# Performance work log

Measured on AMD Instinct MI355X. Metric: run time of the kernel, lower is better.

Reference implementation:

```python
import math
import jax, jax.numpy as jnp
from jax import lax
import numpy as np

D_MODEL = 1024
BATCH = 4
SEQ = 4096
DEPTH = 2

GRID_W = 64
CTX_LEN = 256
N_MOD = 9
D_FF = 2816
EPS = 1e-6
ROPE_BASE = 10000.0
RET_WIDTH = D_MODEL // 2
RET_HEADS = 4
RET_HEAD_DIM = RET_WIDTH // RET_HEADS
RET_CHUNK = 128
S5_WIDTH = D_MODEL - RET_WIDTH
S5_GROUP = 16
S5_GROUPS = S5_WIDTH // S5_GROUP
S5_STATE = 64
S5_DT_MIN = 0.001
S5_DT_MAX = 0.1
AB_IN_WIDTH = 4 * RET_WIDTH + S5_WIDTH
NA_HEADS = 16
NA_HEAD_DIM = D_MODEL // NA_HEADS
NA_KH_MAX = 8
NA_KW = 16
NA_QBLOCK_W = 16
NA_KSPAN_W = 2 * NA_KW
NEG_INF = -1e30


def rms_norm(x, g):
    xf = x.astype(jnp.float32)
    y = xf * lax.rsqrt(jnp.mean(xf * xf, axis=-1, keepdims=True) + EPS)
    return (y * g.astype(jnp.float32)).astype(x.dtype)


def modulate(x, g, shift, scale):
    return rms_norm(x, g) * (1 + scale) + shift


def swiglu(h, w1, w2):
    a, b = jnp.split(h @ w1, 2, axis=-1)
    return (jax.nn.silu(a) * b) @ w2


def axial_rope(x, row, col):
    dh = x.shape[-1]
    half = dh // 2
    quarter = half // 2
    inv = ROPE_BASE ** (-jnp.arange(0, half, 2, dtype=jnp.float32) / half)

    def rot(xp, pos):
        ang = pos.astype(jnp.float32)[:, None] * inv[None, :]
        cos = jnp.cos(ang)[None, :, None, :].astype(x.dtype)
        sin = jnp.sin(ang)[None, :, None, :].astype(x.dtype)
        x1, x2 = xp[..., :quarter], xp[..., quarter:]
        return jnp.concatenate([x1 * cos - x2 * sin, x2 * cos + x1 * sin], axis=-1)

    return jnp.concatenate([rot(x[..., :half], row), rot(x[..., half:], col)], axis=-1)


def retention_scan(q, k, v, log_gamma, s0):
    B, H, L, dk = q.shape
    dv = v.shape[-1]
    C = RET_CHUNK
    N = L // C
    qc = q.reshape(B, H, N, C, dk)
    kc = k.reshape(B, H, N, C, dk)
    vc = v.reshape(B, H, N, C, dv)
    pos = jnp.arange(C, dtype=jnp.float32)
    lg = log_gamma[:, None]
    diff = pos[:, None] - pos[None, :]
    dmask = jnp.where(diff >= 0, jnp.exp(lg[:, :, None] * jnp.maximum(diff, 0.0)), 0.0)
    inner = jnp.einsum('bhnid,bhnjd->bhnij', qc, kc) * dmask[None, :, None]
    o_inner = jnp.einsum('bhnij,bhnje->bhnie', inner, vc)
    k_w = jnp.exp(lg * (C - 1 - pos))
    kv = jnp.einsum('bhnjd,bhnje->nbhde', kc * k_w[None, :, None, :, None], vc)
    chunk_decay = jnp.exp(log_gamma * C)[None, :, None, None]

    def step(s, kv_n):
        return chunk_decay * s + kv_n, s

    s_final, s_prev = lax.scan(step, s0, kv)
    q_w = jnp.exp(lg * (pos + 1.0))
    o_cross = jnp.einsum('bhnid,nbhde->bhnie', qc * q_w[None, :, None, :, None], s_prev)
    return (o_inner + o_cross).reshape(B, H, L, dv), s_final


def retention_mixer(q_l, k_l, v_l, g_l, q_c, k_c, v_c, g_c, decay_logit, row, col, need_ctx):
    def heads(t):
        return t.reshape(t.shape[0], t.shape[1], RET_HEADS, RET_HEAD_DIM)

    def tr(t):
        return jnp.swapaxes(t, 1, 2).astype(jnp.float32)

    kscale = RET_HEAD_DIM ** -0.5
    ql = tr(axial_rope(heads(q_l), row, col))
    kl = tr(axial_rope(heads(k_l), row, col) * kscale)
    vl = tr(heads(v_l))
    qc = tr(heads(q_c))
    kc = tr(heads(k_c) * kscale)
    vc = tr(heads(v_c))
    log_gamma = jax.nn.log_sigmoid(decay_logit.astype(jnp.float32))
    s0 = jnp.zeros((q_l.shape[0], RET_HEADS, RET_HEAD_DIM, RET_HEAD_DIM), jnp.float32)

    def flip(t):
        return jnp.flip(t, axis=2)

    oc_f, sc_f = retention_scan(qc, kc, vc, log_gamma[0], s0)
    oc_b, sc_b = retention_scan(flip(qc), flip(kc), flip(vc), log_gamma[1], s0)
    ol_f, _ = retention_scan(ql, kl, vl, log_gamma[0], sc_f)
    ol_b, _ = retention_scan(flip(ql), flip(kl), flip(vl), log_gamma[1], sc_b)

    def finish(o, g):
        o = o * lax.rsqrt(jnp.mean(o * o, axis=-1, keepdims=True) + EPS)
        Bo, Ho, Lo, do = o.shape
        o = jnp.swapaxes(o, 1, 2).reshape(Bo, Lo, Ho * do)
        return (o * jax.nn.silu(g.astype(jnp.float32))).astype(g.dtype)

    y_l = finish(ol_f + flip(ol_b), g_l)
    y_c = finish(oc_f + flip(oc_b), g_c) if need_ctx else None
    return y_l, y_c


def _ssm_combine(e1, e2):
    a1, b1 = e1
    a2, b2 = e2
    return a1 * a2, a2 * b1 + b2


def ssm_scan(lam_bar, bu):
    a = jnp.broadcast_to(lam_bar, bu.shape)
    _, xs = lax.associative_scan(_ssm_combine, (a, bu), axis=1)
    return xs


def s5_mixer(u_lat, u_ctx, lam_re, lam_im, log_dt, b_re, b_im, c_re, c_im, d_skip, glu_w, glu_b, need_ctx):
    B, L, _ = u_lat.shape
    Lc = u_ctx.shape[1]
    ul = u_lat.astype(jnp.float32).reshape(B, L, S5_GROUPS, S5_GROUP)
    uc = u_ctx.astype(jnp.float32).reshape(B, Lc, S5_GROUPS, S5_GROUP)
    dsk = d_skip.astype(jnp.float32).reshape(S5_GROUPS, S5_GROUP)
    ys_l = dsk * ul
    ys_c = dsk * uc
    for direction in range(2):
        lam = lax.complex(jnp.minimum(lam_re[direction].astype(jnp.float32), -1e-4),
                          lam_im[direction].astype(jnp.float32))
        dt = jnp.exp(log_dt[direction].astype(jnp.float32))[:, None]
        lam_bar = jnp.exp(lam * dt)
        b_bar = ((lam_bar - 1.0) / lam)[..., None] * lax.complex(
            b_re[direction].astype(jnp.float32), b_im[direction].astype(jnp.float32))
        c_mat = lax.complex(c_re[direction].astype(jnp.float32), c_im[direction].astype(jnp.float32))
        if direction == 0:
            order = lambda t: t
        else:
            order = lambda t: jnp.flip(t, axis=1)
        bu_c = jnp.einsum('gpk,blgk->blgp', b_bar, order(uc).astype(jnp.complex64))
        x_c = ssm_scan(lam_bar, bu_c)
        bu_l = jnp.einsum('gpk,blgk->blgp', b_bar, order(ul).astype(jnp.complex64))
        bu_l = bu_l.at[:, 0].add(lam_bar * x_c[:, -1])
        x_l = ssm_scan(lam_bar, bu_l)
        ys_l = ys_l + order(jnp.einsum('gkp,blgp->blgk', c_mat, x_l).real)
        if need_ctx:
            ys_c = ys_c + order(jnp.einsum('gkp,blgp->blgk', c_mat, x_c).real)

    def glu(y, Ly):
        y = jax.nn.gelu(y.reshape(B, Ly, S5_WIDTH))
        y = y * jax.nn.sigmoid(y @ glu_w.astype(jnp.float32) + glu_b.astype(jnp.float32))
        return y.astype(u_lat.dtype)

    y_l = glu(ys_l, L)
    y_c = glu(ys_c, Lc) if need_ctx else None
    return y_l, y_c


def ab_mixer(h_lat, h_ctx, w_in, w_out, decay_logit, lam_re, lam_im, log_dt, b_re, b_im,
             c_re, c_im, d_skip, glu_w, glu_b, row, col, need_ctx):
    cuts = [RET_WIDTH, 2 * RET_WIDTH, 3 * RET_WIDTH, 4 * RET_WIDTH]
    ql, kl, vl, gl, ul = jnp.split(h_lat @ w_in, cuts, axis=-1)
    qc, kc, vc, gc, uc = jnp.split(h_ctx @ w_in, cuts, axis=-1)
    r_l, r_c = retention_mixer(ql, kl, vl, gl, qc, kc, vc, gc, decay_logit, row, col, need_ctx)
    s_l, s_c = s5_mixer(ul, uc, lam_re, lam_im, log_dt, b_re, b_im, c_re, c_im, d_skip, glu_w, glu_b, need_ctx)
    y_l = jnp.concatenate([r_l, s_l], axis=-1) @ w_out
    y_c = (jnp.concatenate([r_c, s_c], axis=-1) @ w_out) if need_ctx else None
    return y_l, y_c


def na_mixer(h_lat, h_ctx, w_qkv, w_o, rpb, need_ctx):
    B, S, _ = h_lat.shape
    rows = S // GRID_W
    kh = min(NA_KH_MAX, rows)
    H, dh = NA_HEADS, NA_HEAD_DIM
    scale = dh ** -0.5
    q, k, v = jnp.split(h_lat @ w_qkv, 3, axis=-1)
    qc, kc, vc = jnp.split(h_ctx @ w_qkv, 3, axis=-1)
    q_g = q.reshape(B, rows, GRID_W, H, dh) * scale
    k_g = k.reshape(B, rows, GRID_W, H, dh)
    v_g = v.reshape(B, rows, GRID_W, H, dh)
    k_c = kc.reshape(B, -1, H, dh)
    v_c = vc.reshape(B, -1, H, dh)
    n_cb = GRID_W // NA_QBLOCK_W
    row_start = jnp.clip(jnp.arange(rows) - kh // 2, 0, rows - kh)
    qcol = np.arange(GRID_W).reshape(n_cb, NA_QBLOCK_W)
    kcol0 = np.clip(np.arange(n_cb) * NA_QBLOCK_W - NA_KW // 2, 0, GRID_W - NA_KSPAN_W)
    kcol = kcol0[:, None] + np.arange(NA_KSPAN_W)
    wstart = np.clip(qcol - NA_KW // 2, 0, GRID_W - NA_KW)
    kc3 = kcol[:, None, :]
    col_valid = jnp.asarray((kc3 >= wstart[..., None]) & (kc3 < wstart[..., None] + NA_KW))
    col_rel = np.clip(kc3 - qcol[..., None], -(NA_KW - 1), NA_KW - 1) + NA_KW - 1
    bias_cols = rpb.astype(jnp.float32)[:, :, col_rel]
    n_loc = kh * NA_KSPAN_W

    def row_block(args):
        r, r0, q_r = args
        k_rows = lax.dynamic_slice_in_dim(k_g, r0, kh, axis=1)
        v_rows = lax.dynamic_slice_in_dim(v_g, r0, kh, axis=1)
        k_blk = k_rows[:, :, kcol]
        v_blk = v_rows[:, :, kcol]
        qb = q_r.reshape(B, n_cb, NA_QBLOCK_W, H, dh)
        s_loc = jnp.einsum('bjqhd,bijlhd->bhjqil', qb, k_blk).astype(jnp.float32)
        rel_r = r0 + jnp.arange(kh) - r + NA_KH_MAX - 1
        bias = jnp.moveaxis(bias_cols[:, rel_r], 1, 3)
        s_loc = jnp.where(col_valid[:, :, None, :], s_loc + bias, NEG_INF)
        s_ctx = jnp.einsum('bjqhd,bkhd->bhjqk', qb, k_c).astype(jnp.float32)
        s = jnp.concatenate([s_loc.reshape(B, H, n_cb, NA_QBLOCK_W, n_loc), s_ctx], axis=-1)
        p = jax.nn.softmax(s, axis=-1).astype(v_g.dtype)
        p_loc = p[..., :n_loc].reshape(B, H, n_cb, NA_QBLOCK_W, kh, NA_KSPAN_W)
        p_ctx = p[..., n_loc:]
        o = (jnp.einsum('bhjqil,bijlhd->bjqhd', p_loc, v_blk)
             + jnp.einsum('bhjqk,bkhd->bjqhd', p_ctx, v_c))
        return o.reshape(B, GRID_W, H * dh)

    o = lax.map(row_block, (jnp.arange(rows), row_start, jnp.moveaxis(q_g, 1, 0)))
    y_l = jnp.moveaxis(o, 0, 1).reshape(B, S, H * dh) @ w_o
    y_c = None
    if need_ctx:
        q_cc = qc.reshape(B, -1, H, dh) * scale
        s = jnp.einsum('bqhd,bkhd->bhqk', q_cc, k_c).astype(jnp.float32)
# ... rest of the reference not shown
```

## Files before the change

kernel.hip:

```cpp
#include <hip/hip_runtime.h>
#include <hip/hip_cooperative_groups.h>
#include <cstdio>
#include <cstdint>
namespace cg = cooperative_groups;

constexpr int DM = 1024, NB = 4, SEQ = 4096, CTXL = 256, FF = 2816, NMOD = 9;
constexpr int ML = NB * SEQ, MC = NB * CTXL, MT = ML + MC;
constexpr int MODW = NMOD * DM;
constexpr float EPS = 1e-6f;

namespace pg8 {
#define PG8_LAS __attribute__((address_space(3)))
typedef unsigned short bf16_t;
typedef short bf16x8 __attribute__((ext_vector_type(8)));
typedef float f32x4 __attribute__((ext_vector_type(4)));
typedef unsigned u32x4 __attribute__((ext_vector_type(4)));
constexpr int BM = 256, BK = 64, HALF = 128, HTB = HALF * BK * 2  , STAGE_BYTES = 8 * HTB, NXCD = 8, WGM = 8;

__host__ __device__ __forceinline__ int lds_byte(int r, int c) { const int st = (r >> 4) * 2 + (c >> 5), rr = r & 15, cc = c & 31, ob = rr * 64 + cc * 2; return st * 1024 + (ob ^ (((ob >> 9) & 1) << 5)); }
__host__ __device__ __forceinline__ void stage_rc(int b, int& R, int& C) { const int st = b / 1024, sb = b % 1024, swz = sb ^ (((sb >> 9) & 1) << 5); R = (st >> 1) * 16 + swz / 64; C = (st & 1) * 32 + (swz % 64) / 2; }
__host__ __device__ __forceinline__ int perm32(int rho) { const int n = rho >> 4, i = rho & 15; return 8 * (i >> 2) + 4 * n + (i & 3); }

struct Unit { int pm, pn, k0, nt, split, which; };
struct Gemm { const bf16_t* A; const bf16_t* Bt; int M, N, K; const bf16_t* A2; const bf16_t* Bt2; };

struct StaticOrder {
    int nM, nN, nwg, G, c, ntk;
    __host__ __device__ void init(int M, int N, int G_, int c_, int K_ = 0) { nM = M / BM; nN = N / BM; nwg = nM * nN; G = G_; c = c_; ntk = K_ / BK; }
    __host__ __device__ bool next(int i, Unit& u) const {
        const long L = (long)i * G + c; if (L >= nwg) return false;
        int wgid = (int)L; { const int q = nwg / NXCD, r = nwg % NXCD, xcd = wgid % NXCD, off = wgid / NXCD; wgid = (xcd < r ? xcd * (q + 1) : r * (q + 1) + (xcd - r) * q) + off; }
        const int nig = WGM * nN, gid = wgid / nig, fm = gid * WGM, gsz = (nM - fm) < WGM ? (nM - fm) : WGM;
        u.pm = fm + ((wgid % nig) % gsz); u.pn = (wgid % nig) / gsz; u.k0 = 0; u.nt = ntk; u.split = 0; u.which = 0; return true;
    }
    __device__ __forceinline__ void a_ready(const Unit&) const {}
    __device__ __forceinline__ void done(const Unit&) const {}
};

struct SplitCtxOrder {
    StaticOrder lat; int nN, nsplit, ntp, npieces, G, c;
    __host__ __device__ void init(int MLAT, int MCTX, int N, int K, int G_, int c_, int nsplit_) { lat.init(MLAT, N, G_, c_, K); nN = N / BM; nsplit = nsplit_; ntp = (K / BK) / nsplit_; npieces = (MCTX / BM) * nN * nsplit_; G = G_; c = c_; }
    __host__ __device__ bool next(int i, Unit& u) const {
        const long L = (long)i * G + c;
        if (L < lat.nwg) return lat.next(i, u);
        const int q = (int)(L - lat.nwg); if (q >= npieces) return false;
        const int ks = q % nsplit, t = q / nsplit; u.pn = t % nN; u.pm = lat.nM + t / nN; u.k0 = ks * ntp; u.nt = ntp; u.split = 1; u.which = 0; return true;
    }
    __device__ __forceinline__ void a_ready(const Unit&) const {}
    __device__ __forceinline__ void done(const Unit&) const {}
};

struct QkVtOrder {
    int G, c, ntk; static constexpr int NLATQK = (ML / BM) * 8, NCTXK = (MC / BM) * 4, NVT = 4 * (MT / BM);
    __host__ __device__ void init(int K, int G_, int c_) { G = G_; c = c_; ntk = K / BK; }
    __host__ __device__ bool next(int i, Unit& u) const {
        long L = (long)i * G + c; if (L >= NLATQK + NCTXK + NVT) return false;
        u.k0 = 0; u.nt = ntk; u.split = 0;
        if (L < NLATQK) { u.which = 0; u.pm = (int)(L >> 3); u.pn = (int)(L & 7); return true; } L -= NLATQK;
        if (L < NVT) { u.which = 1; u.pm = (int)(L & 3); u.pn = (int)(L >> 2); return true; } L -= NVT;
        u.which = 0; u.pm = ML / BM + (int)(L >> 2); u.pn = 4 + (int)(L & 3); return true;
    }
    __device__ __forceinline__ void a_ready(const Unit&) const {}
    __device__ __forceinline__ void done(const Unit&) const {}
};

__device__ __forceinline__ unsigned cvt_pk_bf16(float lo, float hi) { unsigned r; asm volatile("v_cvt_pk_bf16_f32 %0, %1, %2" : "=v"(r) : "v"(lo), "v"(hi)); return r; }
__device__ __forceinline__ float bf_lo(unsigned w) { return __uint_as_float(w << 16); }
__device__ __forceinline__ float bf_hi(unsigned w) { return __uint_as_float(w & 0xffff0000u); }
__device__ __forceinline__ float fsilu(float a) { return a * __builtin_amdgcn_rcpf(1.0f + __expf(-a)); }
__device__ __forceinline__ float fsigmoid(float a) { return __builtin_amdgcn_rcpf(1.0f + __expf(-a)); }

struct EpiSwiglu {
    static constexpr bool PERM = true, AFTER_DRAIN = false;
    bf16_t* O; int ldo;
    __device__ __forceinline__ void operator()(const f32x4 (&acc)[2][2][4][2], const Unit& u, int wr, int wc, int fr, int fq) const {
        const int row0 = u.pm * BM + wr * 64 + fr, col0 = u.pn * HALF + wc * 32 + 8 * fq;
#pragma unroll
        for (int ai = 0; ai < 2; ++ai)
#pragma unroll
            for (int m = 0; m < 4; ++m) {
                bf16_t* rowp = O + (size_t)(row0 + ai * HALF + m * 16) * ldo + col0;
                float h[8];
#pragma unroll
                for (int n = 0; n < 2; ++n)
#pragma unroll
                    for (int i = 0; i < 4; ++i) { const float a = acc[ai][0][m][n][i], b = acc[ai][1][m][n][i]; h[4 * n + i] = fsilu(a) * b; }
                u32x4 w; w.x = cvt_pk_bf16(h[0], h[1]); w.y = cvt_pk_bf16(h[2], h[3]); w.z = cvt_pk_bf16(h[4], h[5]); w.w = cvt_pk_bf16(h[6], h[7]);
                *(u32x4*)rowp = w;
            }
    }
};

struct EpiResid {
    static constexpr bool PERM = false, AFTER_DRAIN = false;
    const float* rin_lat; const float* rin_ctx; float* rout_lat; float* rout_ctx; const float* gate; float* part; float gs;
    __device__ __forceinline__ void operator()(const f32x4 (&acc)[2][2][4][2], const Unit& u, int wr, int wc, int fr, int fq) const {
        const bool lat = u.pm < (ML / BM);
        const int bidx = lat ? (u.pm >> 4) : 4;
        const float* gp = gate + (size_t)bidx * MODW;
        const float* ri = lat ? rin_lat + (size_t)u.pm * BM * DM : rin_ctx + (size_t)(u.pm - ML / BM) * BM * DM;
        float* ro = lat ? rout_lat + (size_t)u.pm * BM * DM : rout_ctx + (size_t)(u.pm - ML / BM) * BM * DM;
        const int col0 = u.pn * BM + wc * 32 + 4 * fq;
        f32x4 gv[2][2];
#pragma unroll
        for (int bj = 0; bj < 2; ++bj)
#pragma unroll
            for (int n = 0; n < 2; ++n) gv[bj][n] = *(const f32x4*)(gp + col0 + bj * HALF + n * 16) * gs;
#pragma unroll
        for (int ai = 0; ai < 2; ++ai)
#pragma unroll
            for (int m = 0; m < 4; ++m) {
                const size_t off = (size_t)(ai * HALF + wr * 64 + m * 16 + fr) * DM + col0;
#pragma unroll
                for (int bj = 0; bj < 2; ++bj)
#pragma unroll
                    for (int n = 0; n < 2; ++n) {
                        if (u.split) { float* o = part + ((size_t)(u.k0 / u.nt) * MC + (size_t)(u.pm - ML / BM) * BM) * DM + off + bj * HALF + n * 16; *(f32x4*)o = gv[bj][n] * acc[ai][bj][m][n]; }
                        else { const f32x4 r = *(const f32x4*)(ri + off + bj * HALF + n * 16); *(f32x4*)(ro + off + bj * HALF + n * 16) = r + gv[bj][n] * acc[ai][bj][m][n]; } }
            }
    }
};

struct EpiWin {
    static constexpr bool PERM = true, AFTER_DRAIN = false;
// ... 298 lines not shown
    const float k = rintf(x * 0.6366197723675814f);
    float r = fmaf(k, -1.5703125f, x); r = fmaf(k, -4.837512969970703125e-4f, r); r = fmaf(k, -7.54978995489188216e-8f, r);
    const float r2 = r * r;
    float sp = 2.7557319e-6f; sp = fmaf(sp, r2, -1.9841270e-4f); sp = fmaf(sp, r2, 8.3333333e-3f); sp = fmaf(sp, r2, -1.6666667e-1f); sp = fmaf(sp * r2, r, r);
    float cp = -2.7557319e-7f; cp = fmaf(cp, r2, 2.4801587e-5f); cp = fmaf(cp, r2, -1.3888889e-3f); cp = fmaf(cp, r2, 4.1666667e-2f); cp = fmaf(cp, r2, -0.5f); cp = fmaf(cp, r2, 1.0f);
    const int q = ((int)k) & 3;
    s = (q == 0) ? sp : (q == 1) ? cp : (q == 2) ? -sp : -cp;
    c = (q == 0) ? cp : (q == 1) ? -sp : (q == 2) ? -cp : sp;
}
__device__ __forceinline__ float gelu_tanh(float v) {
    const float t = 0.7978845608028654f * (v + 0.044715f * v * v * v);
    const float e = __expf(2.0f * t);
    const float th = 1.0f - 2.0f * __builtin_amdgcn_rcpf(e + 1.0f);
    return 0.5f * v * (1.0f + th);
}

__device__ __forceinline__ int map_row(int kind, int n) {
    if (kind == 1) { const int j = n < FF ? n : n - FF; return 256 * (j >> 7) + (n < FF ? 0 : 128) + (j & 127); }
    if (kind == 2 && n < 1024) { const int tile = n >> 8, hh = (n >> 7) & 1, d = n & 127; return 256 * tile + 128 * ((d >> 5) & 1) + 64 * hh + 32 * (d >> 6) + (d & 31); }
    return n;
}
__device__ __forceinline__ void p0_transpose_item(const float* W, int K, int N, int kind, bf16* WT, LAS float* scr, int item, int lane) {
    const int nblk = N / 32, kb = item / nblk, nb = item % nblk, k0 = 64 * kb, n0 = 32 * nb;
    const int drow = map_row(kind, n0);
    float wv[32];
#pragma unroll
    for (int i = 0; i < 32; ++i) { const int kk = 2 * i + (lane >> 5); wv[i] = W[(size_t)(k0 + kk) * N + n0 + (lane & 31)]; }
#pragma unroll
    for (int i = 0; i < 32; ++i) { const int kk = 2 * i + (lane >> 5); scr[kk * 33 + (lane & 31)] = wv[i]; }
    asm volatile("s_waitcnt lgkmcnt(0)" ::: "memory");
    const int c = lane & 7;
#pragma unroll
    for (int j = 0; j < 4; ++j) { const int n = (lane >> 3) + 8 * j; const LAS float* s = scr + (8 * c) * 33 + n;
        v4u o; o.x = cvtpk(s[0 * 33], s[1 * 33]); o.y = cvtpk(s[2 * 33], s[3 * 33]); o.z = cvtpk(s[4 * 33], s[5 * 33]); o.w = cvtpk(s[6 * 33], s[7 * 33]);
        *(v4u*)(WT + (size_t)(drow + n) * K + k0 + 8 * c) = o; }
    asm volatile("s_waitcnt lgkmcnt(0)" ::: "memory");
}

struct WDesc { const float* W; bf16* dst; int K, N, kind, items; };
__device__ __forceinline__ WDesc wdesc(KArgs a, int mi) {
    WDesc d;
    if (mi < 4)       { d.W = a->in[I_W1] + (size_t)mi * DM * 2 * FF; d.dst = (bf16*)(a->ws + WS_W1) + (size_t)mi * 2 * FF * DM; d.K = DM; d.N = 2 * FF; d.kind = 1; }
    else if (mi < 8)  { d.W = a->in[I_W2] + (size_t)(mi - 4) * FF * DM; d.dst = (bf16*)(a->ws + WS_W2) + (size_t)(mi - 4) * DM * FF; d.K = FF; d.N = DM; d.kind = 0; }
    else if (mi == 8) { d.W = a->in[I_WIN]; d.dst = (bf16*)(a->ws + WS_WIN); d.K = DM; d.N = 2560; d.kind = 2; }
    else if (mi == 9) { d.W = a->in[I_WOUT]; d.dst = (bf16*)(a->ws + WS_WOUT); d.K = DM; d.N = DM; d.kind = 0; }
    else if (mi == 10){ d.W = a->in[I_GLUW]; d.dst = (bf16*)(a->ws + WS_GLU); d.K = 512; d.N = 512; d.kind = 0; }
    else if (mi == 11){ d.W = a->in[I_WQKV]; d.dst = (bf16*)(a->ws + WS_WQKV); d.K = DM; d.N = 3072; d.kind = 0; }
    else              { d.W = a->in[I_WO]; d.dst = (bf16*)(a->ws + WS_WO); d.K = DM; d.N = DM; d.kind = 0; }
    d.items = (d.K / 64) * (d.N / 32);
    return d;
}
constexpr int NWMAT = 13;

__device__ __forceinline__ void p0_prologue(KArgs a, LAS unsigned char* lds, int G) {
    const int tid = opaque_tid(), lane = tid & 63, wave = __builtin_amdgcn_readfirstlane(tid >> 6);
    {
        LAS float* sv = (LAS float*)lds;
        LAS float* red = (LAS float*)(lds + 32768);
        bool have = false;
        for (int it = blockIdx.x; it < 2 * (MODW / 64); it += G) {
            if (!have) {
                for (int i = tid; i < 5 * DM; i += NTHREADS) { const int b = i >> 10, k = i & 1023; const float v = b < 4 ? a->in[I_C][b * DM + k] : a->in[I_CCTX][k]; sv[k * 8 + b] = v / (1.0f + expf(-v)); }
                __syncthreads(); have = true;
            }
            const int layer = it / (MODW / 64), n = (it % (MODW / 64)) * 64 + lane;
            const float* wp = a->in[I_WMOD] + (size_t)layer * DM * MODW + n;
            float acc[5] = {0.f, 0.f, 0.f, 0.f, 0.f};
#pragma unroll 16
            for (int kk = 0; kk < 128; ++kk) { const int k = wave * 128 + kk; const float w = wp[(size_t)k * MODW];
                const f32x4 s0 = *(const LAS f32x4*)(sv + k * 8); const float s4 = sv[k * 8 + 4];
                acc[0] = fmaf(s0[0], w, acc[0]); acc[1] = fmaf(s0[1], w, acc[1]); acc[2] = fmaf(s0[2], w, acc[2]); acc[3] = fmaf(s0[3], w, acc[3]); acc[4] = fmaf(s4, w, acc[4]); }
#pragma unroll
            for (int b = 0; b < 5; ++b) red[(wave * 5 + b) * 64 + lane] = acc[b];
            __syncthreads();
            if (tid < 320) { const int b = tid >> 6, l = tid & 63, nn = (it % (MODW / 64)) * 64 + l; float s = a->in[I_BMOD][layer * MODW + nn];
#pragma unroll
                for (int w = 0; w < 8; ++w) s += red[(w * 5 + b) * 64 + l];
                ((float*)(a->ws + WS_MOD))[((size_t)layer * 5 + b) * MODW + nn] = s; }
            __syncthreads();
        }
        __syncthreads();
    }
    const int gtid = blockIdx.x * NTHREADS + tid, GT = G * NTHREADS;
    for (int i = gtid; i < MC * DM / 4; i += GT) ((f32x4*)(a->ws + WS_HCTX))[i] = ((const f32x4*)a->in[I_CTX])[i];
    for (int i = gtid; i < 64 * 32; i += GT) { const int pos = i >> 5, f = i & 31; const float inv = exp2f(-(float)f * (13.287712379549449f / 32.0f));
        float s, c; sincos_acc((float)pos * inv, s, c); ((f32x2*)(a->ws + WS_ROPE))[i] = (f32x2){c, s}; }
    for (int i = gtid; i < 2 * 32 * 64; i += GT) {
        const int p = i & 63, dg = i >> 6;
        const float lr = fminf(a->in[I_LAMRE][i], -1e-4f), li = a->in[I_LAMIM][i], dt = expf(a->in[I_LOGDT][dg]);
        float s, c; sincos_acc(li * dt, s, c); const float mg = expf(lr * dt); const float br = mg * c, bi = mg * s;
        ((f32x2*)(a->ws + WS_LB))[i] = (f32x2){br, bi};
        float s64, c64; sincos_acc(li * dt * 64.0f, s64, c64); const float m64 = expf(lr * dt * 64.0f);
        ((f32x2*)(a->ws + WS_LBT))[i] = (f32x2){m64 * c64, m64 * s64};
        const float nr = br - 1.0f, ni = bi, den = 1.0f / (lr * lr + li * li);
        const float cr = (nr * lr + ni * li) * den, ci = (ni * lr - nr * li) * den;
        for (int k = 0; k < 16; ++k) {
            const float bre = a->in[I_BRE][(size_t)i * 16 + k], bim = a->in[I_BIM][(size_t)i * 16 + k];
            ((bf16*)(a->ws + WS_BBM))[((size_t)dg * 128 + 2 * p) * 16 + k] = (bf16)f2bf(cr * bre - ci * bim);
            ((bf16*)(a->ws + WS_BBM))[((size_t)dg * 128 + 2 * p + 1) * 16 + k] = (bf16)f2bf(cr * bim + ci * bre);
            const float cre = a->in[I_CRE][((size_t)dg * 16 + k) * 64 + p], cim = a->in[I_CIM][((size_t)dg * 16 + k) * 64 + p];
            ((unsigned*)(a->ws + WS_CM))[((size_t)dg * 16 + k) * 64 + p] = cvtpk(cre, -cim);
        }
    }
    {
        LAS float* scr = (LAS float*)(lds + wave * 16384);
        const int gw = blockIdx.x * NWAVES + wave, NGW = G * NWAVES;
        int total = 0;
        for (int mi = 0; mi < NWMAT; ++mi) total += wdesc(a, mi).items;
        for (int it = gw; it < total; it += NGW) {
            int r = it;
            for (int mi = 0; mi < NWMAT; ++mi) { const WDesc d = wdesc(a, mi); if (r < d.items) { p0_transpose_item(d.W, d.K, d.N, d.kind, d.dst, scr, r, lane); break; } r -= d.items; }
        }
    }
}

__device__ __forceinline__ void norm_phase(const float* src_lat, const float* src_ctx, bf16* XN, const float* g, const float* mod  , int ishift, int nrows, int G, const float* part = nullptr, int npart = 0, float* hctx_rw = nullptr) {
    const int tid = opaque_tid(), lane = tid & 63, wave = __builtin_amdgcn_readfirstlane(tid >> 6);
    const int gw = blockIdx.x * NWAVES + wave, NGW = G * NWAVES;
    f32x4 gv[4];
#pragma unroll
    for (int j = 0; j < 4; ++j) gv[j] = *((const f32x4*)g + lane + 64 * j);
    for (int row = gw; row < nrows; row += NGW) {
        const float* xr = row < ML ? src_lat + (size_t)row * DM : src_ctx + (size_t)(row - ML) * DM;
        const int bidx = row < ML ? (row >> 12) : 4;
        const float* sh = mod + (size_t)bidx * MODW + ishift * DM; const float* sc = sh + DM;
        f32x4 v[4]; float s = 0.f;
#pragma unroll
        for (int j = 0; j < 4; ++j) v[j] = *((const f32x4*)xr + lane + 64 * j);
        if (npart > 0 && row >= ML) {
            for (int pp = 0; pp < npart; ++pp) { const float* pr = part + ((size_t)pp * MC + (row - ML)) * DM;
#pragma unroll
                for (int j = 0; j < 4; ++j) v[j] += *((const f32x4*)pr + lane + 64 * j); }
#pragma unroll
            for (int j = 0; j < 4; ++j) *((f32x4*)(hctx_rw + (size_t)(row - ML) * DM) + lane + 64 * j) = v[j];
        }
#pragma unroll
        for (int j = 0; j < 4; ++j) s += (v[j][0] * v[j][0] + v[j][1] * v[j][1]) + (v[j][2] * v[j][2] + v[j][3] * v[j][3]);
        const float rstd = rsqrtf(wave_sum(s) * (1.0f / DM) + EPS);
#pragma unroll
        for (int j = 0; j < 4; ++j) {
            const f32x4 shv = *((const f32x4*)sh + lane + 64 * j), scv = *((const f32x4*)sc + lane + 64 * j);
            const f32x4 y = v[j] * rstd * gv[j] * (scv + 1.0f) + shv;
            *((v2u*)(XN + (size_t)row * DM) + lane + 64 * j) = (v2u){cvtpk(y[0], y[1]), cvtpk(y[2], y[3])};
        }
    }
}
__device__ __forceinline__ void final_norm_phase(float* io, const float* g, int G) {
    const int tid = opaque_tid(), lane = tid & 63, wave = __builtin_amdgcn_readfirstlane(tid >> 6);
    const int gw = blockIdx.x * NWAVES + wave, NGW = G * NWAVES;
    f32x4 gv[4];
#pragma unroll
    for (int j = 0; j < 4; ++j) gv[j] = *((const f32x4*)g + lane + 64 * j);
    for (int row = gw; row < ML; row += NGW) {
        float* xr = io + (size_t)row * DM;
        f32x4 v[4]; float s = 0.f;
#pragma unroll
        for (int j = 0; j < 4; ++j) { v[j] = *((const f32x4*)xr + lane + 64 * j); s += (v[j][0] * v[j][0] + v[j][1] * v[j][1]) + (v[j][2] * v[j][2] + v[j][3] * v[j][3]); }
        const float rstd = rsqrtf(wave_sum(s) * (1.0f / DM) + EPS);
#pragma unroll
        for (int j = 0; j < 4; ++j) *((f32x4*)xr + lane + 64 * j) = v[j] * rstd * gv[j];
    }
}
// ... 305 lines not shown
#pragma unroll
    for (int dir = 0; dir < 2; ++dir) {
        const int dg = dir * 32 + g;
        const f32x2 lb = ((const f32x2*)(a->ws + WS_LB))[dg * 64 + p]; const f32x2 lrr = (f32x2){lb.x, lb.x}, lmi = (f32x2){-lb.y, lb.y};
        bf16x8 bbm[8];
#pragma unroll
        for (int j = 0; j < 8; ++j) { bbm[j] = (bf16x8){0, 0, 0, 0, 0, 0, 0, 0}; if (gq < 2) bbm[j] = *(const bf16x8*)((const bf16*)(a->ws + WS_BBM) + ((size_t)dg * 128 + 16 * j + fr) * 16 + 8 * gq); }
        bf16x8 cm[4];
#pragma unroll
        for (int ks = 0; ks < 4; ++ks) cm[ks] = *(const bf16x8*)((const bf16*)(a->ws + WS_CM) + (size_t)(dg * 16 + fr) * 128 + 32 * ks + 8 * gq);
        f32x2 xv = ((const f32x2*)(a->ws + WS_SF))[((size_t)((b * 32 + g) * 2 + dir) * 68 + c) * 64 + p];
#pragma unroll
        for (int half = 0; half < 2; ++half) {
            const int hs = dir ? 1 - half : half;
#pragma unroll
            for (int q = 0; q < 2; ++q) {
                const int tq = dir ? 1 - q : q;
                s5_bu_block(bbm, ub + (size_t)(32 * hs + 16 * tq) * 512, bu, fr, gq);
#define S5_XST(tl_) *(LAS unsigned*)(xs + (16 * tq + (tl_)) * 256 + (((p >> 2) ^ (tl_)) * 16) + (p & 3) * 4) = cvtpk(xv.x, xv.y);
                if (dir == 0) {
#pragma unroll
                    for (int tl = 0; tl < 16; ++tl) { const f32x2 bv = S5_BUREAD(tl); S5_UPD(bv) S5_XST(tl) }
                } else {
#pragma unroll
                    for (int tl = 15; tl >= 0; --tl) { const f32x2 bv = S5_BUREAD(tl); S5_UPD(bv) S5_XST(tl) }
                }
#undef S5_XST
                asm volatile("s_waitcnt lgkmcnt(0)" ::: "memory");
            }
#pragma unroll
            for (int th = 0; th < 2; ++th) {
                const int row = 16 * th + fr;
                f32x4 d = acc[2 * hs + th];
#pragma unroll
                for (int ks = 0; ks < 4; ++ks) { const bf16x8 xf = *(const LAS bf16x8*)(xs + row * 256 + (((4 * ks + gq) ^ (row & 15)) * 16)); d = MFMA16(cm[ks], xf, d); }
                acc[2 * hs + th] = d;
            }
            asm volatile("s_waitcnt lgkmcnt(0)" ::: "memory");
        }
    }
    const f32x4 dsk = *(const f32x4*)(a->in[I_S5D] + 16 * g + 4 * gq);
    bf16* YS = (bf16*)(a->ws + WS_YS);
#pragma unroll
    for (int T4 = 0; T4 < 4; ++T4) {
        const int t = 16 * T4 + fr; const v2u uw = *(const v2u*)((const bf16*)(a->ws + WS_U) + (size_t)(rowbase + t) * 512 + 16 * g + 4 * gq);
        const f32x4 y = acc[T4] + dsk * (f32x4){blo(uw.x), bhi(uw.x), blo(uw.y), bhi(uw.y)};
        *(v2u*)(YS + (size_t)(rowbase + t) * 512 + 16 * g + 4 * gq) = (v2u){cvtpk(gelu_tanh(y[0]), gelu_tanh(y[1])), cvtpk(gelu_tanh(y[2]), gelu_tanh(y[3]))};
    }
}

constexpr int NA_KSTR = 144, NA_VSTR = 976, NA_VCSTR = 528;
constexpr int NA_VOFF = 480 * NA_KSTR;
constexpr int NA_VCOFF = 256 * NA_KSTR;
__device__ __forceinline__ void na_unit(KArgs a, LAS unsigned char* lds, int unit) {
    const int tid = opaque_tid(), lane = tid & 63, wave = __builtin_amdgcn_readfirstlane(tid >> 6);
    const int rb = unit & 7, cb = (unit >> 3) & 3, h = (unit >> 5) & 15, b = unit >> 9, fr = lane & 15, g = lane >> 4;
    const bf16* QK = (const bf16*)(a->ws + WS_QK); const bf16* VT = (const bf16*)(a->ws + WS_VT); bf16* AO = (bf16*)(a->ws + WS_XN);
    const int kcol0 = min(max(16 * cb - 8, 0), 32);
    const int Rlo = min(max(8 * rb - 4, 0), 56), nrows = min(max(8 * rb + 3, 0), 56) + 8 - Rlo;
    const int r = 8 * rb + wave, r0 = min(max(r - 4, 0), 56);
    {
        const bf16* kg = QK + (size_t)(b * SEQ + Rlo * 64 + kcol0) * 2048 + 1024 + 64 * h;
        { v4u t[8]; const int lim = nrows * 256;
#pragma unroll
          for (int it = 0; it < 8; ++it) { const int n = tid + NTHREADS * it, key = n >> 3, ch = n & 7, kr = key >> 5, co = key & 31; if (n < lim) t[it] = *(const v4u*)(kg + (size_t)(kr * 64 + co) * 2048 + 8 * ch); }
#pragma unroll
          for (int it = 0; it < 8; ++it) { const int n = tid + NTHREADS * it, key = n >> 3, ch = n & 7; if (n < lim) *(LAS v4u*)(lds + key * NA_KSTR + ch * 16) = t[it]; } }
        const bf16* vg = VT + (size_t)(64 * h) * MT + b * SEQ + Rlo * 64 + kcol0;
        { v4u t[8];
#pragma unroll
          for (int it = 0; it < 8; ++it) { const int n = tid + NTHREADS * it, d = n / 60, rem = n - d * 60, kr = rem >> 2, c4 = rem & 3; if (n < 64 * 60 && kr < nrows) t[it] = *(const v4u*)(vg + (size_t)d * MT + kr * 64 + 8 * c4); }
#pragma unroll
          for (int it = 0; it < 8; ++it) { const int n = tid + NTHREADS * it, d = n / 60, rem = n - d * 60, kr = rem >> 2, c4 = rem & 3; if (n < 64 * 60 && kr < nrows) *(LAS v4u*)(lds + NA_VOFF + d * NA_VSTR + (kr * 32 + 8 * c4) * 2) = t[it]; } }
    }
    const int tq0 = b * SEQ + r * 64 + 16 * cb;
    const bf16* qb = QK + (size_t)tq0 * 2048 + 64 * h;
    const unsigned qoff = (unsigned)(fr * 2048 + 8 * g);
    bf16x8 qf[2]; qf[0] = *(const bf16x8*)(qb + qoff); qf[1] = *(const bf16x8*)(qb + qoff + 32);
    const int koffl = (8 * (fr >> 2) + (fr & 3)) * NA_KSTR + 16 * g;
    const int cq = 16 * cb + fr, ws = min(max(cq - 8, 0), 48);
    const int vbase = kcol0 + 8 * g - ws, ibase = kcol0 + 8 * g - cq + 15;
    const float* rpb = a->in[I_RPB] + (size_t)h * 15 * 31;
    f32x4 o[4];
#pragma unroll
    for (int dt = 0; dt < 4; ++dt) o[dt] = (f32x4){0.f, 0.f, 0.f, 0.f};
    float mrun = -1e30f, lsum = 0.f;
    __syncthreads();
#pragma unroll 1
    for (int half = 0; half < 2; ++half) {
        if (half == 1) {
            __syncthreads();
            const bf16* kg = QK + (size_t)(ML + b * CTXL) * 2048 + 1024 + 64 * h;
            v4u t[8];
#pragma unroll
            for (int it = 0; it < 4; ++it) { const int n = tid + NTHREADS * it, key = n >> 3, ch = n & 7; t[it] = *(const v4u*)(kg + (size_t)key * 2048 + 8 * ch); }
            const bf16* vg = VT + (size_t)(64 * h) * MT + ML + b * CTXL;
#pragma unroll
            for (int it = 0; it < 4; ++it) { const int n = tid + NTHREADS * it, d = n >> 5, c = n & 31; t[4 + it] = *(const v4u*)(vg + (size_t)d * MT + 8 * c); }
#pragma unroll
            for (int it = 0; it < 4; ++it) { const int n = tid + NTHREADS * it, key = n >> 3, ch = n & 7; *(LAS v4u*)(lds + key * NA_KSTR + ch * 16) = t[it]; }
#pragma unroll
            for (int it = 0; it < 4; ++it) { const int n = tid + NTHREADS * it, d = n >> 5, c = n & 31; *(LAS v4u*)(lds + NA_VCOFF + d * NA_VCSTR + c * 16) = t[4 + it]; }
            __syncthreads();
        }
        const int kbase = half == 0 ? (r0 - Rlo) * 32 : 0;
        const LAS unsigned char* kl = lds + kbase * NA_KSTR + koffl;
        const LAS unsigned char* vl = half == 0 ? lds + NA_VOFF + fr * NA_VSTR + (kbase + 8 * g) * 2 : lds + NA_VCOFF + fr * NA_VCSTR + (8 * g) * 2;
        const int vstr16 = 16 * (half == 0 ? NA_VSTR : NA_VCSTR);
#pragma unroll 1
        for (int qt = 0; qt < 2; ++qt) {
            f32x4 sc[4][2];
#pragma unroll
            for (int ii = 0; ii < 4; ++ii) {
                const int i = 4 * qt + ii;
                const LAS unsigned char* kp = kl + i * 32 * NA_KSTR;
                f32x4 sa = (f32x4){0.f, 0.f, 0.f, 0.f}, sb = sa;
                sa = MFMA16(*(const LAS bf16x8*)kp, qf[0], sa); sa = MFMA16(*(const LAS bf16x8*)(kp + 64), qf[1], sa);
                sb = MFMA16(*(const LAS bf16x8*)(kp + 4 * NA_KSTR), qf[0], sb); sb = MFMA16(*(const LAS bf16x8*)(kp + 4 * NA_KSTR + 64), qf[1], sb);
                if (half == 0) {
                    const float* bp = rpb + (r0 + i - r + 7) * 31;
#pragma unroll
                    for (int rr = 0; rr < 4; ++rr) { const float b0 = bp[min(max(ibase + rr, 0), 30)], b1 = bp[min(max(ibase + 4 + rr, 0), 30)];
                        sa[rr] = (unsigned)(vbase + rr) < 16u ? sa[rr] + b0 : -1e30f; sb[rr] = (unsigned)(vbase + 4 + rr) < 16u ? sb[rr] + b1 : -1e30f; }
                }
                sc[ii][0] = sa; sc[ii][1] = sb;
            }
            float mx = -1e30f;
#pragma unroll
            for (int ii = 0; ii < 4; ++ii)
#pragma unroll
                for (int t = 0; t < 2; ++t) mx = fmaxf(mx, fmaxf(fmaxf(sc[ii][t][0], sc[ii][t][1]), fmaxf(sc[ii][t][2], sc[ii][t][3])));
            mx = fmaxf(mx, __shfl_xor(mx, 16)); mx = fmaxf(mx, __shfl_xor(mx, 32));
            const float mnew = fmaxf(mrun, mx);
            const float resc = __builtin_amdgcn_exp2f((mrun - mnew) * 1.4426950408889634f);
            mrun = mnew; lsum *= resc;
#pragma unroll
            for (int dt = 0; dt < 4; ++dt) o[dt] = o[dt] * resc;
            const float mneg = -mnew * 1.4426950408889634f;
            float ls = 0.f;
#pragma unroll
            for (int ii = 0; ii < 4; ++ii)
#pragma unroll
                for (int t = 0; t < 2; ++t)
#pragma unroll
                    for (int rr = 0; rr < 4; ++rr) { const float pv = __builtin_amdgcn_exp2f(fmaf(sc[ii][t][rr], 1.4426950408889634f, mneg)); sc[ii][t][rr] = pv; ls += pv; }
            lsum += ls;
#pragma unroll
            for (int ii = 0; ii < 4; ++ii) {
                const bf16x8 pf = pack8(sc[ii][0], sc[ii][1]);
#pragma unroll
                for (int dt = 0; dt < 4; ++dt) o[dt] = MFMA16(*(const LAS bf16x8*)(vl + dt * vstr16 + (4 * qt + ii) * 64), pf, o[dt]);
            }
        }
    }
    lsum += __shfl_xor(lsum, 16); lsum += __shfl_xor(lsum, 32);
    const float rl = 1.0f / lsum;
    bf16* ob = AO + (size_t)tq0 * DM + 64 * h;
#pragma unroll
    for (int dt = 0; dt < 4; ++dt)
        *(v2u*)(ob + (unsigned)(fr * DM + 16 * dt + 4 * g)) = (v2u){cvtpk(o[dt][0] * rl, o[dt][1] * rl), cvtpk(o[dt][2] * rl, o[dt][3] * rl)};
    __syncthreads();
}

#ifndef STAGE
#define STAGE 6
#endif
#define GSYNC() xcd_barrier(bar)
#ifndef REP_A
#define REP_A 1
#endif
#ifndef REP_B
#define REP_B 1
#endif
#ifndef REP_MODE
#define REP_MODE 0
#endif
#ifndef REP_G1
#define REP_G1 1
#endif
#ifndef REP_G2
#define REP_G2 1
#endif
#ifndef REP_P0
#define REP_P0 1
#endif
#ifndef REP_NORM
#define REP_NORM 1
#endif
#ifndef REP_N
#define REP_N 1
#endif

template <class Epi>
__device__ __forceinline__ void run_gemm(LAS unsigned char* lds, const bf16* A, const bf16* Bt, int M, int N, int K, int G, const Epi& E) {
    pg8::Gemm g{A, Bt, M, N, K, A, Bt}; pg8::StaticOrder S; S.init(M, N, G, (int)blockIdx.x, K);
    pg8::gemm_phase<Epi, pg8::StaticOrder, true, true>(lds, g, S, E);
}
template <class Epi>
__device__ __forceinline__ void run_gemm_splitctx(LAS unsigned char* lds, const bf16* A, const bf16* Bt, int N, int K, int nsplit, int G, const Epi& E) {
    pg8::Gemm g{A, Bt, MT, N, K, A, Bt}; pg8::SplitCtxOrder S; S.init(ML, MC, N, K, G, (int)blockIdx.x, nsplit);
    pg8::gemm_phase<Epi, pg8::SplitCtxOrder, true, true>(lds, g, S, E);
}

__device__ __forceinline__ void ffn_block(KArgs a, LAS unsigned char* lds, const XcdBarrier& bar, int G, int layer, int f, const float* rin_lat, const float* rin_ctx, int nrows, const float* part_in, int npart_in) {
    const float* MODL = (const float*)(a->ws + WS_MOD) + (size_t)layer * 5 * MODW;
    float* hl = a->out; float* hc = (float*)(a->ws + WS_HCTX);
    bf16* XN = (bf16*)(a->ws + WS_XN); bf16* HID = (bf16*)(a->ws + WS_HID);
    const bf16* W1b = (const bf16*)(a->ws + WS_W1) + (size_t)(layer * 2 + f) * 2 * FF * DM;
    const bf16* W2b = (const bf16*)(a->ws + WS_W2) + (size_t)(layer * 2 + f) * DM * FF;
    for (int rep = 1; rep < REP_NORM; ++rep) { norm_phase(rin_lat, rin_ctx, XN, a->in[I_NORMG] + (size_t)(layer * 3 + (f ? 2 : 0)) * DM, MODL, f ? 6 : 0, nrows, G, nullptr, 0, hc); GSYNC(); }
    norm_phase(rin_lat, rin_ctx, XN, a->in[I_NORMG] + (size_t)(layer * 3 + (f ? 2 : 0)) * DM, MODL, f ? 6 : 0, nrows, G, part_in, npart_in, hc);
    GSYNC();
    for (int rep = 0; rep < REP_G1; ++rep) {
    { pg8::EpiSwiglu E{HID, FF}; run_gemm(lds, XN, W1b, nrows, 2 * FF, DM, G, E); }
    GSYNC(); }
    for (int rep = 0; rep < REP_G2; ++rep) {
    { pg8::EpiResid E{rin_lat, rin_ctx, hl, hc, MODL + (f ? 8 : 2) * DM, (float*)(a->ws + WS_PARTF), rep == REP_G2 - 1 ? 0.5f : 0.0f};
      if (nrows == MT) run_gemm_splitctx(lds, HID, W2b, DM, FF, 11, G, E); else run_gemm(lds, HID, W2b, nrows, DM, FF, G, E); }
    GSYNC(); }
}

__global__ void __launch_bounds__(NTHREADS, 2) fwd_megakernel(Args a_unused) {
#define a kargs()
    extern __shared__ __attribute__((aligned(16))) unsigned char lds_raw[];
    LAS unsigned char* lds = (LAS unsigned char*)lds_raw;
    cg::grid_group grid = cg::this_grid();
    const int G = gridDim.x;
#define LANEWAVE() const int tid = opaque_tid(), lane = tid & 63, wave = __builtin_amdgcn_readfirstlane(tid >> 6)
#define hl (a->out)
#define hc ((float*)(a->ws + WS_HCTX))
#define XN ((bf16*)(a->ws + WS_XN))
#define MOD0 ((const float*)(a->ws + WS_MOD))
#define MOD1 (MOD0 + 5 * MODW)

    if (threadIdx.x < 8) ((LAS unsigned*)(lds + BARLDS_OFF))[threadIdx.x] = 0u;
    __syncthreads();
    const XcdBarrier bar = xcd_barrier_post((unsigned*)(a->ws + WS_BAR), (volatile LAS unsigned*)(lds + BARLDS_OFF));

    for (int rep = 1; rep < REP_P0; ++rep) { p0_prologue(a, lds, G); __syncthreads(); }
    p0_prologue(a, lds, G);
    grid.sync();
    xcd_barrier_census(bar);

    if (STAGE == 0) {
        const int gtid = blockIdx.x * NTHREADS + opaque_tid(), GT = G * NTHREADS;
        for (int i = gtid; i < ML * DM / 4; i += GT) ((f32x4*)hl)[i] = ((const f32x4*)a->in[I_X])[i];
        GSYNC();
    }
    if (STAGE >= 1) ffn_block(a, lds, bar, G, 0, 0, a->in[I_X], hc, MT, nullptr, 0);
    if (STAGE >= 2) {
        norm_phase(hl, hc, XN, a->in[I_NORMG] + 1 * DM, MOD0, 3, MT, G, (const float*)(a->ws + WS_PARTF), 11, hc);
        GSYNC();
        { pg8::EpiWin E{(bf16*)(a->ws + WS_QKVG), (bf16*)(a->ws + WS_U), (const float*)(a->ws + WS_ROPE)}; run_gemm(lds, XN, (const bf16*)(a->ws + WS_WIN), MT, 2560, DM, G, E); }
        GSYNC();
        for (int rep = 0; rep < REP_A; ++rep) {
        { LANEWAVE(); for (int u = blockIdx.x; u < 544 + 2176; u += G) { if (rep > 0 && ((REP_MODE == 1 && u >= 544) || (REP_MODE == 2 && u < 544))) continue; if (u < 544) r1_unit(a, lds, u); else s1_unit(a, lds + wave * S5_WLDS, (u - 544) * 8 + wave, lane); } }
        GSYNC(); }
        r2_items(a, G); s2_items(a, G);
        GSYNC();
        for (int rep = 0; rep < REP_B; ++rep) {
        { LANEWAVE(); for (int u = blockIdx.x; u < 544 + 1088; u += G) { if (rep > 0 && ((REP_MODE == 1 && u >= 544) || (REP_MODE == 2 && u < 544))) continue; if (u < 544) r3_unit(a, lds, u); else s3_unit(a, lds + wave * S5_WLDS, (u - 544) * 8 + wave, lane); } }
        GSYNC(); }
        { pg8::EpiGlu E{(const bf16*)(a->ws + WS_YS), XN, a->in[I_GLUB]}; run_gemm(lds, (const bf16*)(a->ws + WS_YS), (const bf16*)(a->ws + WS_GLU), MT, 512, 512, G, E); }
        GSYNC();
        { pg8::EpiResid E{hl, hc, hl, hc, MOD0 + 5 * DM, (float*)(a->ws + WS_PARTM), 1.0f}; run_gemm_splitctx(lds, XN, (const bf16*)(a->ws + WS_WOUT), DM, DM, 8, G, E); }
        GSYNC();
    }
    if (STAGE >= 3) ffn_block(a, lds, bar, G, 0, 1, hl, hc, MT, (const float*)(a->ws + WS_PARTM), 8);
    if (STAGE >= 4) ffn_block(a, lds, bar, G, 1, 0, hl, hc, MT, (const float*)(a->ws + WS_PARTF), 11);
    if (STAGE >= 5) {
        norm_phase(hl, hc, XN, a->in[I_NORMG] + 4 * DM, MOD1, 3, MT, G, (const float*)(a->ws + WS_PARTF), 11, hc);
        GSYNC();
        { pg8::EpiQkVt E{(bf16*)(a->ws + WS_QK), (bf16*)(a->ws + WS_VT)};
          pg8::Gemm g{XN, (const bf16*)(a->ws + WS_WQKV), MT, 2048, DM, (const bf16*)(a->ws + WS_WQKV) + (size_t)2048 * DM, XN};
          pg8::QkVtOrder S; S.init(DM, G, (int)blockIdx.x);
          pg8::gemm_phase<pg8::EpiQkVt, pg8::QkVtOrder, true, true>(lds, g, S, E); }
        GSYNC();
        for (int rep = 0; rep < REP_N; ++rep) {
        for (int u = blockIdx.x; u < 2048; u += G) na_unit(a, lds, u);
        GSYNC(); }
        { pg8::EpiResid E{hl, hc, hl, hc, MOD1 + 5 * DM, nullptr, 1.0f}; run_gemm(lds, XN, (const bf16*)(a->ws + WS_WO), ML, DM, DM, G, E); }
        GSYNC();
    }
    if (STAGE >= 6) ffn_block(a, lds, bar, G, 1, 1, hl, hc, ML, nullptr, 0);
    final_norm_phase(a->out, a->in[I_FINALG], G);
#undef a
#undef hl
#undef hc
#undef XN
#undef MOD0
#undef MOD1
}

extern "C" void kernel_launch(void* const* d_in, const int* in_sizes, int n_in, void* d_out, int out_size, void* d_ws, size_t ws_size, hipStream_t stream) {
    static int grid = 0;
    if (grid == 0) {
        if (n_in != 26 || out_size != ML * DM || ws_size < WS_END) { fprintf(stderr, "kernel_launch: unexpected problem (n_in %d, out %d, ws %zu)\n", n_in, out_size, ws_size); grid = -1; return; }
        int dev = 0, cus = 0, per_cu = 0;
        if (hipGetDevice(&dev) != hipSuccess || hipDeviceGetAttribute(&cus, hipDeviceAttributeMultiprocessorCount, dev) != hipSuccess) { grid = -1; return; }
        if (hipFuncSetAttribute((const void*)fwd_megakernel, hipFuncAttributeMaxDynamicSharedMemorySize, LDS_BYTES) != hipSuccess) { fprintf(stderr, "kernel_launch: hipFuncSetAttribute failed\n"); grid = -1; return; }
        if (hipOccupancyMaxActiveBlocksPerMultiprocessor(&per_cu, (const void*)fwd_megakernel, NTHREADS, LDS_BYTES) != hipSuccess || per_cu < 1) { fprintf(stderr, "kernel_launch: occupancy query failed (%d)\n", per_cu); (void)hipGetLastError(); grid = -1; return; }
        grid = cus * per_cu;
    }
    if (grid < 0) return;
    if (hipMemsetAsync((char*)d_ws + WS_BAR, 0, 16384, stream) != hipSuccess) { fprintf(stderr, "kernel_launch: memset failed\n"); return; }
    Args a{};
    for (int i = 0; i < 26; ++i) a.in[i] = (const float*)d_in[i];
    a.out = (float*)d_out; a.ws = (unsigned char*)d_ws; a.probe = 0; a.pad = 0;
    void* args[] = {&a};
    hipError_t e = hipLaunchCooperativeKernel((const void*)fwd_megakernel, dim3(grid), dim3(NTHREADS), args, LDS_BYTES, stream);
    if (e != hipSuccess) fprintf(stderr, "kernel_launch: cooperative launch failed: %s (grid %d)\n", hipGetErrorString(e), grid);
}
```

Before: 2.079 ms.

## Rebalance S5 and weight-transpose work across blocks, stage NATTEN bias in LDS

Replaces the round-robin split of retention and S5 units with separate loops. When the grid is 256 blocks, S5 units are dealt so the first 32 blocks, which also carry retention units, get fewer S5 items. The prologue weight-transpose items use the same uneven split, with fewer items for the first 32 blocks. The NATTEN relative position bias table is copied into LDS once per unit instead of being read from global memory inside the inner loop. The aim is to shorten the tail of the slowest blocks before each grid barrier, at the cost of hard-coded assumptions about grid size and a new LDS region that could overlap other buffers.

```diff
diff --git a/kernel.hip b/kernel.hip
--- a/kernel.hip
+++ b/kernel.hip
@@ -70,6 +70,10 @@
 __device__ __forceinline__ float fsilu(float a) { return a * __builtin_amdgcn_rcpf(1.0f + __expf(-a)); }
 __device__ __forceinline__ float fsigmoid(float a) { return __builtin_amdgcn_rcpf(1.0f + __expf(-a)); }
 
+__device__ __forceinline__ void wt_store16(const void* base, unsigned off, u32x4 v) {
+    const __amdgpu_buffer_rsrc_t rs = __builtin_amdgcn_make_buffer_rsrc((void*)base, 0, 0x7fffffff, 0x00020000);
+    __builtin_amdgcn_raw_buffer_store_b128(v, rs, off, 0, 16);
+}
 struct EpiSwiglu {
     static constexpr bool PERM = true, AFTER_DRAIN = false;
     bf16_t* O; int ldo;
@@ -474,8 +478,9 @@
 }
 constexpr int NWMAT = 13;
 
-__device__ __forceinline__ void p0_prologue(KArgs a, LAS unsigned char* lds, int G) {
+__device__ __forceinline__ void p0_prologue(KArgs a, LAS unsigned char* lds, int G, int parts = 7) {
     const int tid = opaque_tid(), lane = tid & 63, wave = __builtin_amdgcn_readfirstlane(tid >> 6);
+    if (parts & 1)
     {
         LAS float* sv = (LAS float*)lds;
         LAS float* red = (LAS float*)(lds + 32768);
@@ -524,12 +529,15 @@
             ((unsigned*)(a->ws + WS_CM))[((size_t)dg * 16 + k) * 64 + p] = cvtpk(cre, -cim);
         }
     }
-    {
+    if (parts & 4) {
         LAS float* scr = (LAS float*)(lds + wave * 16384);
         const int gw = blockIdx.x * NWAVES + wave, NGW = G * NWAVES;
         int total = 0;
         for (int mi = 0; mi < NWMAT; ++mi) total += wdesc(a, mi).items;
-        for (int it = gw; it < total; it += NGW) {
+        const int nshort = G == 256 ? 32 : 0, per_s = 8, per_l = G == 256 ? 11 : (total + NGW - 1) / NGW;
+        const int it0 = (int)blockIdx.x < nshort ? gw * per_s : nshort * NWAVES * per_s + (gw - nshort * NWAVES) * per_l;
+        const int it1 = min(total, it0 + ((int)blockIdx.x < nshort ? per_s : per_l));
+        for (int it = it0; it < it1; ++it) {
             int r = it;
             for (int mi = 0; mi < NWMAT; ++mi) { const WDesc d = wdesc(a, mi); if (r < d.items) { p0_transpose_item(d.W, d.K, d.N, d.kind, d.dst, scr, r, lane); break; } r -= d.items; }
         }
@@ -941,6 +949,7 @@
 constexpr int NA_KSTR = 144, NA_VSTR = 976, NA_VCSTR = 528;
 constexpr int NA_VOFF = 480 * NA_KSTR;
 constexpr int NA_VCOFF = 256 * NA_KSTR;
+constexpr int NA_RPBOFF = NA_VOFF + 64 * NA_VSTR;
 __device__ __forceinline__ void na_unit(KArgs a, LAS unsigned char* lds, int unit) {
     const int tid = opaque_tid(), lane = tid & 63, wave = __builtin_amdgcn_readfirstlane(tid >> 6);
     const int rb = unit & 7, cb = (unit >> 3) & 3, h = (unit >> 5) & 15, b = unit >> 9, fr = lane & 15, g = lane >> 4;
@@ -969,7 +978,8 @@
     const int koffl = (8 * (fr >> 2) + (fr & 3)) * NA_KSTR + 16 * g;
     const int cq = 16 * cb + fr, ws = min(max(cq - 8, 0), 48);
     const int vbase = kcol0 + 8 * g - ws, ibase = kcol0 + 8 * g - cq + 15;
-    const float* rpb = a->in[I_RPB] + (size_t)h * 15 * 31;
+    LAS float* rpbl = (LAS float*)(lds + NA_RPBOFF);
+    if (tid < 15 * 31) rpbl[tid] = a->in[I_RPB][(size_t)h * 15 * 31 + tid];
     f32x4 o[4];
 #pragma unroll
     for (int dt = 0; dt < 4; ++dt) o[dt] = (f32x4){0.f, 0.f, 0.f, 0.f};
@@ -1007,7 +1017,7 @@
                 sa = MFMA16(*(const LAS bf16x8*)kp, qf[0], sa); sa = MFMA16(*(const LAS bf16x8*)(kp + 64), qf[1], sa);
                 sb = MFMA16(*(const LAS bf16x8*)(kp + 4 * NA_KSTR), qf[0], sb); sb = MFMA16(*(const LAS bf16x8*)(kp + 4 * NA_KSTR + 64), qf[1], sb);
                 if (half == 0) {
-                    const float* bp = rpb + (r0 + i - r + 7) * 31;
+                    const LAS float* bp = rpbl + (r0 + i - r + 7) * 31;
 #pragma unroll
                     for (int rr = 0; rr < 4; ++rr) { const float b0 = bp[min(max(ibase + rr, 0), 30)], b1 = bp[min(max(ibase + 4 + rr, 0), 30)];
                         sa[rr] = (unsigned)(vbase + rr) < 16u ? sa[rr] + b0 : -1e30f; sb[rr] = (unsigned)(vbase + 4 + rr) < 16u ? sb[rr] + b1 : -1e30f; }
@@ -1080,6 +1090,11 @@
 #define REP_N 1
 #endif
 
+__device__ __forceinline__ int s_deal(int c, int j, int G, int nS, int n_lo) {
+    if (G != 256) { const int v = c + j * G; return v < nS ? v : -1; }
+    if (c < 32) return j < n_lo ? c * n_lo + j : -1;
+    const int v = 32 * n_lo + (c - 32) + 224 * j; return v < nS ? v : -1;
+}
 template <class Epi>
 __device__ __forceinline__ void run_gemm(LAS unsigned char* lds, const bf16* A, const bf16* Bt, int M, int N, int K, int G, const Epi& E) {
     pg8::Gemm g{A, Bt, M, N, K, A, Bt}; pg8::StaticOrder S; S.init(M, N, G, (int)blockIdx.x, K);
@@ -1126,7 +1141,10 @@
     __syncthreads();
     const XcdBarrier bar = xcd_barrier_post((unsigned*)(a->ws + WS_BAR), (volatile LAS unsigned*)(lds + BARLDS_OFF));
 
-    for (int rep = 1; rep < REP_P0; ++rep) { p0_prologue(a, lds, G); __syncthreads(); }
+#ifndef REP_P0_PARTS
+#define REP_P0_PARTS 7
+#endif
+    for (int rep = 1; rep < REP_P0; ++rep) { p0_prologue(a, lds, G, REP_P0_PARTS); __syncthreads(); }
     p0_prologue(a, lds, G);
     grid.sync();
     xcd_barrier_census(bar);
@@ -1143,12 +1161,14 @@
         { pg8::EpiWin E{(bf16*)(a->ws + WS_QKVG), (bf16*)(a->ws + WS_U), (const float*)(a->ws + WS_ROPE)}; run_gemm(lds, XN, (const bf16*)(a->ws + WS_WIN), MT, 2560, DM, G, E); }
         GSYNC();
         for (int rep = 0; rep < REP_A; ++rep) {
-        { LANEWAVE(); for (int u = blockIdx.x; u < 544 + 2176; u += G) { if (rep > 0 && ((REP_MODE == 1 && u >= 544) || (REP_MODE == 2 && u < 544))) continue; if (u < 544) r1_unit(a, lds, u); else s1_unit(a, lds + wave * S5_WLDS, (u - 544) * 8 + wave, lane); } }
+        { LANEWAVE(); if (!(rep > 0 && REP_MODE == 2)) for (int u = blockIdx.x; u < 544; u += G) r1_unit(a, lds, u);
+          if (!(rep > 0 && REP_MODE == 1)) for (int j = 0; ; ++j) { const int v = s_deal((int)blockIdx.x, j, G, 2176, 5); if (v < 0) break; s1_unit(a, lds + wave * S5_WLDS, v * 8 + wave, lane); } }
         GSYNC(); }
         r2_items(a, G); s2_items(a, G);
         GSYNC();
         for (int rep = 0; rep < REP_B; ++rep) {
-        { LANEWAVE(); for (int u = blockIdx.x; u < 544 + 1088; u += G) { if (rep > 0 && ((REP_MODE == 1 && u >= 544) || (REP_MODE == 2 && u < 544))) continue; if (u < 544) r3_unit(a, lds, u); else s3_unit(a, lds + wave * S5_WLDS, (u - 544) * 8 + wave, lane); } }
+        { LANEWAVE(); if (!(rep > 0 && REP_MODE == 2)) for (int u = blockIdx.x; u < 544; u += G) r3_unit(a, lds, u);
+          if (!(rep > 0 && REP_MODE == 1)) for (int j = 0; ; ++j) { const int v = s_deal((int)blockIdx.x, j, G, 1088, 3); if (v < 0) break; s3_unit(a, lds + wave * S5_WLDS, v * 8 + wave, lane); } }
         GSYNC(); }
         { pg8::EpiGlu E{(const bf16*)(a->ws + WS_YS), XN, a->in[I_GLUB]}; run_gemm(lds, (const bf16*)(a->ws + WS_YS), (const bf16*)(a->ws + WS_GLU), MT, 512, 512, G, E); }
         GSYNC();
```

Measured after the change: 2.052 ms. No clear change (-1.3%).
